# Kernel tuning notes

Hardware: AMD Instinct MI355X
Metric: run time of the kernel (lower is better)

## Reference

```python
"""Hybrid diffusion / flow-matching backbone layer over latent tokens with a context prefix.

One trunk layer (DEPTH of them, stacked weights) = two adaLN-modulated residual sub-layers:
  1) parallel token-mixer branches with sigmoid-gated merge (Griffin-style):
     - branch A: multi-head latent attention (DeepSeek-V3 style low-rank q / kv, decoupled
       rotary key with 2-D axial rotary over the latent grid, QK-norm); latent queries attend
       in one softmax to all latent keys + all context keys, context queries attend to context keys.
     - branch B: FNet Fourier mixing: Re(FFT2 over (positions, group channels)) per channel group,
       context and latent as separate sequences, then a linear map.
     One combined input projection feeds both branches and their gates; one output projection.
  2) expert-choice routed SwiGLU mixture of experts (16 experts, capacity factor 2), each
     sample's latent tokens (and each sample's context tokens) routed as their own set.
Inputs:  x (BATCH, SEQ, D_MODEL), c (BATCH, D_MODEL), ctx (BATCH, CTX_LEN, D_MODEL), c_ctx (D_MODEL,)
Output:  latent stream (BATCH, SEQ, D_MODEL)
"""
import jax, jax.numpy as jnp
from jax import lax

D_MODEL = 1024
BATCH = 32
SEQ = 2048
DEPTH = 1

GRID_W = 64
CTX_LEN = 256
MLA_HEADS = 8
QK_NOPE = 64
QK_ROPE = 32
QK_DIM = QK_NOPE + QK_ROPE
V_DIM = 64
Q_LORA = 384
KV_LORA = 256
ROPE_THETA = 10000.0
Q_BLOCK = 128
F_GROUPS = 4
F_GROUP_DIM = 128
D_F = F_GROUPS * F_GROUP_DIM
OFF_Q = 0
OFF_KV = OFF_Q + Q_LORA
OFF_KPE = OFF_KV + KV_LORA
OFF_F = OFF_KPE + QK_ROPE
OFF_GA = OFF_F + D_F
OFF_GB = OFF_GA + D_MODEL
N_IN = OFF_GB + D_MODEL
N_EXPERTS = 16
D_EXPERT = 512
CAPACITY_FACTOR = 2
EPS = 1e-6


def _rms(x, g):
    xf = x.astype(jnp.float32)
    y = xf * lax.rsqrt(jnp.mean(xf * xf, axis=-1, keepdims=True) + EPS)
    return (y * g.astype(jnp.float32)).astype(x.dtype)


def _modulate(h, shift, scale):
    return h * (1.0 + scale) + shift


def _axial_tables(pos_row, pos_col, dtype):
    half = QK_ROPE // 2
    n_freq = half // 2
    inv_freq = 1.0 / (ROPE_THETA ** (jnp.arange(n_freq, dtype=jnp.float32) / n_freq))

    def tab(pos):
        ang = pos.astype(jnp.float32)[:, None] * inv_freq[None, :]
        ang = jnp.concatenate([ang, ang], axis=-1)[None, :, None, :]
        return jnp.cos(ang).astype(dtype), jnp.sin(ang).astype(dtype)

    cr, sr = tab(pos_row)
    cc, scol = tab(pos_col)
    return cr, sr, cc, scol


def _rope_axis(x, cos, sin):
    x1, x2 = jnp.split(x, 2, axis=-1)
    return x * cos + jnp.concatenate([-x2, x1], axis=-1) * sin


def _rope_2d(x, tabs):
    cr, sr, cc, scol = tabs
    xr, xc = jnp.split(x, 2, axis=-1)
    return jnp.concatenate([_rope_axis(xr, cr, sr), _rope_axis(xc, cc, scol)], axis=-1)


def _mla_qkv(p, q_a_g, kv_a_g, w_q_up, w_kv_up, q_g, k_g, tabs):
    """p: combined projection (B, T, N_IN). Returns q, k (B,T,H,QK_DIM), v (B,T,H,V_DIM)."""
    B, T, _ = p.shape
    cq = _rms(p[..., OFF_Q:OFF_KV], q_a_g)
    ckv = _rms(p[..., OFF_KV:OFF_KPE], kv_a_g)
    k_pe = p[..., OFF_KPE:OFF_F]
    q = (cq @ w_q_up).reshape(B, T, MLA_HEADS, QK_DIM)
    kv = (ckv @ w_kv_up).reshape(B, T, MLA_HEADS, QK_NOPE + V_DIM)
    k_nope, v = kv[..., :QK_NOPE], kv[..., QK_NOPE:]
    k = jnp.concatenate([k_nope, jnp.broadcast_to(k_pe[:, :, None, :], (B, T, MLA_HEADS, QK_ROPE))], axis=-1)
    q = _rms(q, q_g)
    k = _rms(k, k_g)
    if tabs is not None:
        q = jnp.concatenate([q[..., :QK_NOPE], _rope_2d(q[..., QK_NOPE:], tabs)], axis=-1)
        k = jnp.concatenate([k[..., :QK_NOPE], _rope_2d(k[..., QK_NOPE:], tabs)], axis=-1)
    return q, k, v


def _attend_dense(q, k, v):
    s = jnp.einsum('bqhd,bkhd->bhqk', q, k, preferred_element_type=jnp.float32) * (QK_DIM ** -0.5)
    pr = jax.nn.softmax(s, axis=-1).astype(v.dtype)
    return jnp.einsum('bhqk,bkhd->bqhd', pr, v)


def _attend_latent(q, k_lat, v_lat, k_ctx, v_ctx):
    """Latent queries: one softmax over all latent keys + all context keys, swept in query blocks."""
    B, T, H, _ = q.shape
    k_all = jnp.concatenate([k_lat, k_ctx], axis=1)
    v_all = jnp.concatenate([v_lat, v_ctx], axis=1)
    nb = T // Q_BLOCK
    qb = jnp.moveaxis(q.reshape(B, nb, Q_BLOCK, H, QK_DIM), 1, 0)
    o = lax.map(lambda qi: _attend_dense(qi, k_all, v_all), qb)
    return jnp.moveaxis(o, 0, 1).reshape(B, T, H * V_DIM)


def _fourier(f):
    """Re(FFT2) over (positions, channels) of each channel group; f (B, T, D_F)."""
    B, T, _ = f.shape
    fg = f.reshape(B, T, F_GROUPS, F_GROUP_DIM).astype(jnp.float32)
    y = jnp.fft.fft2(fg, axes=(1, 3), norm="ortho").real
    return y.reshape(B, T, D_F).astype(f.dtype)


def _expert_choice(h, w_r, w_g, w_u, w_d):
    """Each expert picks its top-C tokens of each sample's set; h (B, T, D)."""
    B, T, D = h.shape
    cap = (CAPACITY_FACTOR * T) // N_EXPERTS
    logits = jnp.einsum('btd,de->bte', h, w_r, preferred_element_type=jnp.float32)
    aff = jax.nn.softmax(logits, axis=-1)
    gate, idx = lax.top_k(jnp.swapaxes(aff, 1, 2), cap)
    xe = jax.vmap(lambda hb, ib: hb[ib])(h, idx)
    a = jnp.einsum('becd,edf->becf', xe, w_g)
    u = jnp.einsum('becd,edf->becf', xe, w_u)
    ye = jnp.einsum('becf,efd->becd', jax.nn.silu(a) * u, w_d) * gate[..., None].astype(h.dtype)
    return jax.vmap(lambda yb, ib: jnp.zeros((T, D), yb.dtype).at[ib.reshape(-1)].add(yb.reshape(-1, D)))(ye, idx)


def _merge(p, attn_o, four_o, w_o_attn, w_fourier, w_out):
    ga = jax.nn.sigmoid(p[..., OFF_GA:OFF_GB])
    gb = jax.nn.sigmoid(p[..., OFF_GB:N_IN])
    return (ga * (attn_o @ w_o_attn) + gb * (four_o @ w_fourier)) @ w_out


def setup_inputs(seed: int = 0) -> dict:
    key = jax.random.key(seed)
    ks = jax.random.split(key, 24)
    L, D = DEPTH, D_MODEL

    def nrm(k, shape, fan_in, mult=1.0):
        return jax.random.normal(k, shape, jnp.float32) * (mult * fan_in ** -0.5)

    def gain(k, shape):
        return 1.0 + 0.02 * jax.random.normal(k, shape, jnp.float32)

    return {
        "x": jax.random.normal(ks[0], (BATCH, SEQ, D), jnp.float32),
        "c": jax.random.normal(ks[1], (BATCH, D), jnp.float32),
        "ctx": jax.random.normal(ks[2], (BATCH, CTX_LEN, D), jnp.float32),
        "c_ctx": 0.5 * jax.random.normal(ks[3], (D,), jnp.float32),
        "w_mod": nrm(ks[4], (L, D, 6 * D), D, 0.5),
        "b_mod": 0.02 * jax.random.normal(ks[5], (L, 6 * D), jnp.float32),
        "norm1_g": gain(ks[6], (L, D)),
        "w_in": nrm(ks[7], (L, D, N_IN), D),
        "q_a_norm_g": gain(ks[8], (L, Q_LORA)),
        "kv_a_norm_g": gain(ks[9], (L, KV_LORA)),
        "w_q_up": nrm(ks[10], (L, Q_LORA, MLA_HEADS * QK_DIM), Q_LORA),
        "w_kv_up": nrm(ks[11], (L, KV_LORA, MLA_HEADS * (QK_NOPE + V_DIM)), KV_LORA),
        "q_norm_g": gain(ks[12], (L, QK_DIM)),
        "k_norm_g": gain(ks[13], (L, QK_DIM)),
        "w_o_attn": nrm(ks[14], (L, MLA_HEADS * V_DIM, D), MLA_HEADS * V_DIM),
        "w_fourier": nrm(ks[15], (L, D_F, D), D_F),
        "w_out": nrm(ks[16], (L, D, D), D),
        "norm2_g": gain(ks[17], (L, D)),
        "w_router": nrm(ks[18], (L, D, N_EXPERTS), D),
        "w_e_gate": nrm(ks[19], (L, N_EXPERTS, D, D_EXPERT), D),
        "w_e_up": nrm(ks[20], (L, N_EXPERTS, D, D_EXPERT), D),
        "w_e_down": nrm(ks[21], (L, N_EXPERTS, D_EXPERT, D), D_EXPERT),
    }


def reference(x, c, ctx, c_ctx, w_mod, b_mod, norm1_g, w_in, q_a_norm_g, kv_a_norm_g,
              w_q_up, w_kv_up, q_norm_g, k_norm_g, w_o_attn, w_fourier, w_out, norm2_g,
              w_router, w_e_gate, w_e_up, w_e_down):
    T = x.shape[1]
    rows = T // GRID_W
    pos_row = jnp.repeat(jnp.arange(rows, dtype=jnp.int32), GRID_W)
    pos_col = jnp.tile(jnp.arange(GRID_W, dtype=jnp.int32), rows)
    tabs = _axial_tables(pos_row, pos_col, x.dtype)
    s_lat = jax.nn.silu(c)
    s_ctx = jax.nn.silu(c_ctx)

    for l in range(DEPTH):
        last = l == DEPTH - 1
        mod_l = (s_lat @ w_mod[l] + b_mod[l])[:, None, :]
        mod_c = s_ctx @ w_mod[l] + b_mod[l]
        sh1, sc1, g1, sh2, sc2, g2 = jnp.split(mod_l, 6, axis=-1)
        csh1, csc1, cg1, csh2, csc2, cg2 = jnp.split(mod_c, 6, axis=-1)

        h = _modulate(_rms(x, norm1_g[l]), sh1, sc1)
        hc = _modulate(_rms(ctx, norm1_g[l]), csh1, csc1)
        p = h @ w_in[l]
        pc = hc @ w_in[l]
        mla_w = (q_a_norm_g[l], kv_a_norm_g[l], w_q_up[l], w_kv_up[l], q_norm_g[l], k_norm_g[l])
        q, k, v = _mla_qkv(p, *mla_w, tabs)
        qc, kc, vc = _mla_qkv(pc, *mla_w, None)
        attn_lat = _attend_latent(q, k, v, kc, vc)
        four_lat = _fourier(p[..., OFF_F:OFF_GA])
        x = x + g1 * _merge(p, attn_lat, four_lat, w_o_attn[l], w_fourier[l], w_out[l])

        if not last:
            B = ctx.shape[0]
            attn_ctx = _attend_dense(qc, kc, vc).reshape(B, CTX_LEN, MLA_HEADS * V_DIM)
            four_ctx = _fourier(pc[..., OFF_F:OFF_GA])
            ctx = ctx + cg1 * _merge(pc, attn_ctx, four_ctx, w_o_attn[l], w_fourier[l], w_out[l])

        moe_w = (w_router[l], w_e_gate[l], w_e_up[l], w_e_down[l])
        h2 = _modulate(_rms(x, norm2_g[l]), sh2, sc2)
        x = x + g2 * _expert_choice(h2, *moe_w)
        if not last:
            hc2 = _modulate(_rms(ctx, norm2_g[l]), csh2, csc2)
            ctx = ctx + cg2 * _expert_choice(hc2, *moe_w)
    return x
```

## Files before the change

kernel.hip:

```cpp
#include <hip/hip_runtime.h>
#include <hip/hip_cooperative_groups.h>
#include <cstdio>
#include <cstring>
#include <cstdint>
namespace cg = cooperative_groups;

#define DI __device__ __forceinline__
typedef unsigned short bf16_t;
typedef short bf16x8 __attribute__((ext_vector_type(8)));
typedef float f32x16 __attribute__((ext_vector_type(16)));
#define MFMA(a, b, c) __builtin_amdgcn_mfma_f32_32x32x16_bf16((a), (b), (c), 0, 0, 0)

constexpr int NB = 32, SEQ = 2048, DM = 1024, NT = NB * SEQ, CTXL = 256, NC = NB * CTXL;
constexpr int NH = 8, QKD = 96, VD = 64, QL = 384, KVL = 256, NKEY = SEQ + CTXL;
constexpr int N_IN = 3232, NINP = 3328;
constexpr int NE = 16, DE = 512, CAP = 256;
constexpr float EPS = 1e-6f;
constexpr int LDQKV = 672, LDCKV = 288;
constexpr int NTH = 512, NWV = 8;
constexpr int SMEM_BYTES = 147456;

struct TJob {
  const float* src; bf16_t* dst; const float* scale;
  int K, ldS, n_off, n_cnt, dst_row0, mode, batch, tiles_n, tile_start, pad0;
// ... 9 lines not shown
  bf16_t *h, *pqkv, *pckv, *pf, *pg, *Q, *K, *Vt, *attn_o, *ABt, *four_o, *m, *h2, *hmid;
  float *aff, *gate;
  int* idx;
  int* inv;
  bf16_t* Y;
  TJob jobs[NJOBS];
  int n_ttiles, pad1;
};

typedef float f32x2v __attribute__((ext_vector_type(2)));
typedef __bf16 bf16x2v __attribute__((ext_vector_type(2)));
DI unsigned pk_bf16(float lo, float hi) { f32x2v v = {lo, hi}; bf16x2v b = __builtin_convertvector(v, bf16x2v); return __builtin_bit_cast(unsigned, b); }
DI int tid_() { int t = threadIdx.x; asm volatile("" : "+v"(t)); return t; }
DI float bf_lo(unsigned u) { return __uint_as_float(u << 16); }
DI float bf_hi(unsigned u) { return __uint_as_float(u & 0xffff0000u); }
DI bf16_t f2bf(float f) { return (bf16_t)(pk_bf16(f, 0.f) & 0xffffu); }
DI float sigmoidf_(float x) { return 1.f / (1.f + __expf(-x)); }
DI int crow(int i, int hh) { return (i & 3) + 8 * (i >> 2) + 4 * hh; }
DI float wave_sum(float v) {
#pragma unroll
  for (int o = 32; o >= 1; o >>= 1) v += __shfl_xor(v, o);
  return v;
}
DI f32x16 zero16() { f32x16 z;
#pragma unroll
  for (int i = 0; i < 16; ++i) z[i] = 0.f; return z; }
DI void wait_vm0() { asm volatile("s_waitcnt vmcnt(0)" ::: "memory"); }
DI void wait_lgkm0() { asm volatile("s_waitcnt lgkmcnt(0)" ::: "memory"); }
DI void bar_() { __builtin_amdgcn_s_barrier(); }
DI void lds_sync() { wait_lgkm0(); bar_(); }
#define GLDS(gp, lp) __builtin_amdgcn_global_load_lds((const unsigned*)(gp), (__attribute__((address_space(3))) unsigned*)(lp), 16, 0, 0)
#define SB_ __builtin_amdgcn_sched_barrier(0)

template <int TM, int TN, int WM, int WN, bool SUMSQ, class AF, class BF>
DI void gemm8(f32x16 (&acc)[TM][TN], AF arow, BF brow, int K, char* smem, float& sumsq) {
  constexpr int RA = 32 * TM * WM, RB = 32 * TN * WN;
  constexpr int LDR = 128, STAGE = (RA + RB) * LDR;
  static_assert(WM * WN == NWV, "waves");
  static_assert(2 * STAGE <= SMEM_BYTES, "smem");
  static_assert(RA <= 256 && RB <= 256 && RA % 32 == 0 && RB % 32 == 0, "shape");
  const int t = tid_(), lane = t & 63, w = t >> 6, r = lane & 31, hh = lane >> 5;
  const int wm = w % WM, wn = w / WM;
  const int row0 = t >> 3;
  const int c = (t & 7) ^ ((row0 >> 1) & 7);
  const bool a0v = row0 < RA, a1v = row0 + 64 < RA, a2v = row0 + 128 < RA, a3v = row0 + 192 < RA;
  const bool b0v = row0 < RB, b1v = row0 + 64 < RB, b2v = row0 + 128 < RB, b3v = row0 + 192 < RB;
  const bf16_t* pa0 = arow(a0v ? row0 : 0) + c * 8;
  const bf16_t* pa1 = arow(a1v ? row0 + 64 : 0) + c * 8;
  const bf16_t* pa2 = arow(a2v ? row0 + 128 : 0) + c * 8;
  const bf16_t* pa3 = arow(a3v ? row0 + 192 : 0) + c * 8;
  const bf16_t* pb0 = brow(b0v ? row0 : 0) + c * 8;
  const bf16_t* pb1 = brow(b1v ? row0 + 64 : 0) + c * 8;
  const bf16_t* pb2 = brow(b2v ? row0 + 128 : 0) + c * 8;
  const bf16_t* pb3 = brow(b3v ? row0 + 192 : 0) + c * 8;
  {
    char* l_ = smem + t * 16; char* m_ = l_ + RA * LDR;
    if (a0v) GLDS(pa0, l_); if (a1v) GLDS(pa1, l_ + 8192); if (a2v) GLDS(pa2, l_ + 16384); if (a3v) GLDS(pa3, l_ + 24576);
    if (b0v) GLDS(pb0, m_); if (b1v) GLDS(pb1, m_ + 8192); if (b2v) GLDS(pb2, m_ + 16384); if (b3v) GLDS(pb3, m_ + 24576);
  }
  wait_vm0(); bar_();
  const int nk = K >> 6;
  const int sw = (r >> 1) & 7;
  const int aoff = (wm * TM * 32 + r) * LDR, boff = RA * LDR + (wn * TN * 32 + r) * LDR;
  auto compute = [&](const char* cur, char* nxt, int ko, bool issue) {
    const char* As = cur + aoff;
    const char* Bs = cur + boff;
    char* l_ = nxt + t * 16; char* m_ = l_ + RA * LDR;
    bf16x8 a0[TM], b0[TN], a1[TM], b1[TN];
#define LOADF(A_, B_, ks) do { const int po_ = (((ks) * 2 + hh) ^ sw) * 16; \
      _Pragma("unroll") for (int tm = 0; tm < TM; ++tm) A_[tm] = *(const bf16x8*)(As + tm * 32 * LDR + po_); \
      _Pragma("unroll") for (int tn = 0; tn < TN; ++tn) B_[tn] = *(const bf16x8*)(Bs + tn * 32 * LDR + po_); } while (0)
#define MMF(A_, B_) do { if (SUMSQ) { uint4 u = __builtin_bit_cast(uint4, B_[0]); \
        float e0 = bf_lo(u.x), e1 = bf_hi(u.x), e2 = bf_lo(u.y), e3 = bf_hi(u.y), e4 = bf_lo(u.z), e5 = bf_hi(u.z), e6 = bf_lo(u.w), e7 = bf_hi(u.w); \
        sumsq += e0 * e0 + e1 * e1 + e2 * e2 + e3 * e3 + e4 * e4 + e5 * e5 + e6 * e6 + e7 * e7; } \
      _Pragma("unroll") for (int tm = 0; tm < TM; ++tm) _Pragma("unroll") for (int tn = 0; tn < TN; ++tn) acc[tm][tn] = MFMA(A_[tm], B_[tn], acc[tm][tn]); } while (0)
    LOADF(a0, b0, 0);
    LOADF(a1, b1, 1);
    SB_;
    if (issue) { if (a0v) GLDS(pa0 + ko, l_); if (a1v) GLDS(pa1 + ko, l_ + 8192); }
    SB_;
    __builtin_amdgcn_s_setprio(1);
    MMF(a0, b0);
    LOADF(a0, b0, 2);
    SB_;
    if (issue) { if (a2v) GLDS(pa2 + ko, l_ + 16384); if (a3v) GLDS(pa3 + ko, l_ + 24576); }
    SB_;
    MMF(a1, b1);
    LOADF(a1, b1, 3);
    SB_;
    if (issue) { if (b0v) GLDS(pb0 + ko, m_); if (b1v) GLDS(pb1 + ko, m_ + 8192); }
    SB_;
    MMF(a0, b0);
    SB_;
    if (issue) { if (b2v) GLDS(pb2 + ko, m_ + 16384); if (b3v) GLDS(pb3 + ko, m_ + 24576); }
    SB_;
    MMF(a1, b1);
    __builtin_amdgcn_s_setprio(0);
  };
  for (int kt = 0; kt < nk - 1; ++kt) {
    SB_;
    compute(smem + (kt & 1) * STAGE, smem + ((kt + 1) & 1) * STAGE, (kt + 1) * 64, true);
    SB_;
    wait_vm0(); bar_();
  }
  SB_;
  compute(smem + ((nk - 1) & 1) * STAGE, smem, 0, false);
  SB_;
  lds_sync();
}

template <int TM, int TN, int WM, int WN, class F>
DI void stage_tile(const f32x16 (&acc)[TM][TN], char* tile, int pitch, F f) {
  const int t = tid_(), lane = t & 63, w = t >> 6, r = lane & 31, hh = lane >> 5;
  const int wm = w % WM, wn = w / WM;
#pragma unroll
  for (int tm = 0; tm < TM; ++tm)
#pragma unroll
    for (int tn = 0; tn < TN; ++tn) {
      char* d = tile + (wn * TN * 32 + tn * 32 + r) * pitch + (wm * TM * 32 + tm * 32 + 4 * hh) * 2;
#pragma unroll
      for (int q = 0; q < 4; ++q) {
        uint2 o; o.x = pk_bf16(f(acc[tm][tn][4 * q]), f(acc[tm][tn][4 * q + 1])); o.y = pk_bf16(f(acc[tm][tn][4 * q + 2]), f(acc[tm][tn][4 * q + 3]));
        *(uint2*)(d + 16 * q) = o;
      }
    }
}
template <class RF>
DI void copy_tile(const char* tile, int pitch, int rows, int lch, RF dst, int ch0, int ch1) {
  const int t = tid_();
  const int total = rows << lch;
  for (int id = t; id < total; id += NTH) {
    const int row = id >> lch, ch = id & ((1 << lch) - 1);
    if (ch >= ch0 && ch < ch1) *(uint4*)(dst(row) + ch * 8) = *(const uint4*)(tile + row * pitch + ch * 16);
  }
}

DI void transpose_tile(const TJob& j, int tile, char* smem) {
  const int t = tid_();
  const int tpb = (j.K >> 6) * j.tiles_n;
  const int bi = tile / tpb, rem = tile % tpb;
  const int kt = rem / j.tiles_n, ntile = rem % j.tiles_n;
// ... 135 lines not shown
    const float* src0 = (R0 < NT) ? p.x + (size_t)R0 * DM : p.ctx + (size_t)(R0 - NT) * DM;
    const float* src1 = has1 ? ((R1 < NT) ? p.x + (size_t)R1 * DM : p.ctx + (size_t)(R1 - NT) * DM) : src0;
    const float* md0 = p.mod + ((R0 < NT) ? (R0 >> 11) : 32) * 6144;
    const float* md1 = p.mod + ((has1 && R1 < NT) ? (R1 >> 11) : 32) * 6144;
    float4 v0[4], v1[4]; float s0 = 0.f, s1 = 0.f;
#pragma unroll
    for (int i = 0; i < 4; ++i) { v0[i] = *(const float4*)(src0 + lane * 4 + 256 * i); v1[i] = *(const float4*)(src1 + lane * 4 + 256 * i); }
#pragma unroll
    for (int i = 0; i < 4; ++i) { s0 += v0[i].x * v0[i].x + v0[i].y * v0[i].y + v0[i].z * v0[i].z + v0[i].w * v0[i].w; s1 += v1[i].x * v1[i].x + v1[i].y * v1[i].y + v1[i].z * v1[i].z + v1[i].w * v1[i].w; }
    s0 = wave_sum(s0); s1 = wave_sum(s1);
    const float r0 = rsqrtf(s0 * (1.f / DM) + EPS), r1 = rsqrtf(s1 * (1.f / DM) + EPS);
#pragma unroll
    for (int i = 0; i < 4; ++i) {
      const int d = lane * 4 + 256 * i;
      const float4 g = *(const float4*)(p.norm1_g + d);
      {
        const float4 sh = *(const float4*)(md0 + d), sc = *(const float4*)(md0 + 1024 + d);
        uint2 o; o.x = pk_bf16(v0[i].x * r0 * g.x * (1.f + sc.x) + sh.x, v0[i].y * r0 * g.y * (1.f + sc.y) + sh.y);
        o.y = pk_bf16(v0[i].z * r0 * g.z * (1.f + sc.z) + sh.z, v0[i].w * r0 * g.w * (1.f + sc.w) + sh.w);
        *(uint2*)(p.h + (size_t)R0 * DM + d) = o;
      }
      if (has1) {
        const float4 sh = *(const float4*)(md1 + d), sc = *(const float4*)(md1 + 1024 + d);
        uint2 o; o.x = pk_bf16(v1[i].x * r1 * g.x * (1.f + sc.x) + sh.x, v1[i].y * r1 * g.y * (1.f + sc.y) + sh.y);
        o.y = pk_bf16(v1[i].z * r1 * g.z * (1.f + sc.z) + sh.z, v1[i].w * r1 * g.w * (1.f + sc.w) + sh.w);
        *(uint2*)(p.h + (size_t)R1 * DM + d) = o;
      }
    }
  }
}

DI void phase2(const Params& p, char* smem) {
  const int xcd = blockIdx.x & 7, jl = blockIdx.x >> 3, nl = gridDim.x >> 3;
  for (int L = jl; L < 416 + 8; L += nl) {
    int tokTile, ft; const bool lat = L < 416;
    if (lat) { const int tg = L / 104, rem = L % 104; ft = rem >> 3; tokTile = xcd * 32 + tg * 8 + (rem & 7); }
    else { const int u = L - 416; tokTile = 256 + xcd * 4 + (u >> 1); ft = 1 + (u & 1); }
    f32x16 acc[4][2];
#pragma unroll
    for (int a = 0; a < 4; ++a)
#pragma unroll
      for (int b = 0; b < 2; ++b) acc[a][b] = zero16();
    const bf16_t* Ab = p.WinT + (size_t)ft * 256 * DM;
    const bf16_t* Bb = p.h + (size_t)tokTile * 256 * DM;
    float dummy = 0.f;
    gemm8<4, 2, 2, 4, false>(acc, [&](int row) { return Ab + (size_t)row * DM; }, [&](int row) { return Bb + (size_t)row * DM; }, DM, smem, dummy);
    if (ft >= 5) stage_tile<4, 2, 2, 4>(acc, smem, 528, [](float v) { return sigmoidf_(v); });
    else stage_tile<4, 2, 2, 4>(acc, smem, 528, [](float v) { return v; });
    lds_sync();
    if (lat) {
      const size_t tok0 = (size_t)tokTile * 256;
      if (ft < 3) { bf16_t* base = p.pqkv + tok0 * LDQKV + ft * 256; copy_tile(smem, 528, 256, 5, [&](int row) { return base + (size_t)row * LDQKV; }, 0, ft == 2 ? 20 : 32); }
      else if (ft < 5) { bf16_t* base = p.pf + tok0 * 512 + (ft - 3) * 256; copy_tile(smem, 528, 256, 5, [&](int row) { return base + (size_t)row * 512; }, 0, 32); }
      else { bf16_t* base = p.pg + tok0 * 2048 + (ft - 5) * 256; copy_tile(smem, 528, 256, 5, [&](int row) { return base + (size_t)row * 2048; }, 0, 32); }
    } else {
      const size_t ct0 = (size_t)(tokTile - 256) * 256;
      bf16_t* base = p.pckv + ct0 * LDCKV + ft * 256 - 384;
      copy_tile(smem, 528, 256, 5, [&](int row) { return base + (size_t)row * LDCKV; }, ft == 1 ? 16 : 0, ft == 1 ? 32 : 20);
    }
    lds_sync();
  }
}

DI void rope_pair(float& x1, float& x2, const float* tab) { const float c = tab[0], s = tab[1]; const float a = x1 * c - x2 * s, b = x2 * c + x1 * s; x1 = a; x2 = b; }

DI void phase3(const Params& p, char* smem) {
  const int t = tid_(), lane = t & 63, w = t >> 6, r = lane & 31, hh = lane >> 5;
  const int nKV = 288, nQ = 256, nCh = 128;
  const int xcd = blockIdx.x & 7, jl = blockIdx.x >> 3, nl = gridDim.x >> 3;
  for (int it = jl; it < nKV + nQ + nCh; it += nl) {
    if (it < nKV) {
      const int tl_ = it >> 3, hd = it & 7;
      const bool lat = tl_ < 32;
      const bf16_t* Bb; int ldb; const bf16_t* kpeb;
      int b, key0;
      if (lat) { const int tokTile = xcd * 32 + tl_; Bb = p.pqkv + (size_t)tokTile * 256 * LDQKV + QL; ldb = LDQKV; kpeb = p.pqkv + (size_t)tokTile * 256 * LDQKV + 640; b = tokTile >> 3; key0 = (tokTile & 7) * 256; }
      else { const int ct = xcd * 4 + (tl_ - 32); Bb = p.pckv + (size_t)ct * 256 * LDCKV; ldb = LDCKV; kpeb = Bb + 256; b = ct; key0 = SEQ; }
      const bf16_t* Ab = p.WkvT + (size_t)hd * 128 * KVL;
      f32x16 acc[4][1];
#pragma unroll
      for (int a = 0; a < 4; ++a) acc[a][0] = zero16();
      float sumsq = 0.f;
      gemm8<4, 1, 1, 8, true>(acc, [&](int row) { return Ab + (size_t)row * KVL; }, [&](int row) { return Bb + (size_t)row * ldb; }, KVL, smem, sumsq);
      sumsq += __shfl_xor(sumsq, 32);
      const float ra = rsqrtf(sumsq * (1.f / KVL) + EPS);
      const int tl = w * 32 + r;
      const int key = key0 + tl;
      float kp[16];
#pragma unroll
      for (int q = 0; q < 4; ++q) {
        const uint2 u = *(const uint2*)(kpeb + (size_t)tl * ldb + 8 * q + 4 * hh);
        kp[4 * q + 0] = bf_lo(u.x); kp[4 * q + 1] = bf_hi(u.x); kp[4 * q + 2] = bf_lo(u.y); kp[4 * q + 3] = bf_hi(u.y);
      }
// ... 199 lines not shown
#pragma unroll
      for (int s2 = 0; s2 < 2; ++s2) {
        uint4 pu;
        pu.x = pk_bf16(s[t2][8 * s2 + 0], s[t2][8 * s2 + 1]); pu.y = pk_bf16(s[t2][8 * s2 + 2], s[t2][8 * s2 + 3]);
        pu.z = pk_bf16(s[t2][8 * s2 + 4], s[t2][8 * s2 + 5]); pu.w = pk_bf16(s[t2][8 * s2 + 6], s[t2][8 * s2 + 7]);
        const bf16x8 pb = __builtin_bit_cast(bf16x8, pu);
#pragma unroll
        for (int vt = 0; vt < 2; ++vt) {
          const char* vp = cur + KBYTES + (vt * 32 + r) * VROW + (t2 * 32 + 16 * s2 + 4 * hh) * 2;
          const uint2 lo = *(const uint2*)(vp), hi = *(const uint2*)(vp + 16);
          uint4 vu; vu.x = lo.x; vu.y = lo.y; vu.z = hi.x; vu.w = hi.y;
          o[vt] = MFMA(__builtin_bit_cast(bf16x8, vu), pb, o[vt]);
        }
      }
    SB_;
    if (more) { char* nxt = smem + ((kt + 1) & 1) * STAGE; ATT_STORE(nxt); }
    __syncthreads();
  }
  lrun += __shfl_xor(lrun, 32);
  const float inv = 1.f / lrun;
  const int b = bh >> 3, hd = bh & 7;
  bf16_t* od = p.attn_o + (size_t)(b * SEQ + qpos) * 512 + hd * 64;
#pragma unroll
  for (int vt = 0; vt < 2; ++vt)
#pragma unroll
    for (int q = 0; q < 4; ++q) {
      uint2 ou; ou.x = pk_bf16(o[vt][4 * q] * inv, o[vt][4 * q + 1] * inv); ou.y = pk_bf16(o[vt][4 * q + 2] * inv, o[vt][4 * q + 3] * inv);
      *(uint2*)(od + vt * 32 + 8 * q + 4 * hh) = ou;
    }
}

DI void phase4(const Params& p, char* smem) {
  const int t = tid_(), lane = t & 63, w = t >> 6, r = lane & 31, hh = lane >> 5;
  const int nDft = 72, nAtt = 256;
  const int xcd = blockIdx.x & 7, jl = blockIdx.x >> 3, nl = gridDim.x >> 3;
  for (int it = jl; it < nDft + nAtt; it += nl) {
    if (it < nDft) {
      const int bl = it / 18, rem = it % 18, ct = rem / 9, kt = rem % 9, b = xcd * 4 + bl;
      const int wm = w & 3, wn = w >> 2;
      const bf16_t* Ab = p.ABt + (size_t)(b * 512 + ct * 256) * 4096;
      const bf16_t* Cb = p.posM + (size_t)kt * 128 * 2048;
      const bf16_t* Sb = p.posM + (size_t)(1152 + kt * 128) * 2048;
      f32x16 acc1[2][2], acc2[2][2];
#pragma unroll
      for (int a = 0; a < 2; ++a)
#pragma unroll
        for (int c = 0; c < 2; ++c) { acc1[a][c] = zero16(); acc2[a][c] = zero16(); }
      float dummy = 0.f;
      gemm8<2, 2, 4, 2, false>(acc1, [&](int row) { return Ab + (size_t)row * 4096; }, [&](int row) { return Cb + (size_t)row * 2048; }, 2048, smem, dummy);
      gemm8<2, 2, 4, 2, false>(acc2, [&](int row) { return Ab + (size_t)row * 4096 + 2048; }, [&](int row) { return Sb + (size_t)row * 2048; }, 2048, smem, dummy);
      const float sc = 1.f / 512.f;
#pragma unroll
      for (int tm = 0; tm < 2; ++tm)
#pragma unroll
        for (int tn = 0; tn < 2; ++tn) {
          const int kpos = kt * 128 + wn * 64 + tn * 32 + r;
          const int moff = ct * 256 + wm * 64 + tm * 32 + 4 * hh;
          if (kpos <= 1024) {
            bf16_t* d = p.four_o + (size_t)(b * SEQ + kpos) * 512 + moff;
#pragma unroll
            for (int q = 0; q < 4; ++q) {
              uint2 ou; ou.x = pk_bf16((acc1[tm][tn][4 * q] - acc2[tm][tn][4 * q]) * sc, (acc1[tm][tn][4 * q + 1] - acc2[tm][tn][4 * q + 1]) * sc);
              ou.y = pk_bf16((acc1[tm][tn][4 * q + 2] - acc2[tm][tn][4 * q + 2]) * sc, (acc1[tm][tn][4 * q + 3] - acc2[tm][tn][4 * q + 3]) * sc);
              *(uint2*)(d + 8 * q) = ou;
            }
          }
          if (kpos >= 1 && kpos <= 1023) {
            bf16_t* d = p.four_o + (size_t)(b * SEQ + 2048 - kpos) * 512 + moff;
#pragma unroll
            for (int q = 0; q < 4; ++q) {
              uint2 ou; ou.x = pk_bf16((acc1[tm][tn][4 * q] + acc2[tm][tn][4 * q]) * sc, (acc1[tm][tn][4 * q + 1] + acc2[tm][tn][4 * q + 1]) * sc);
              ou.y = pk_bf16((acc1[tm][tn][4 * q + 2] + acc2[tm][tn][4 * q + 2]) * sc, (acc1[tm][tn][4 * q + 3] + acc2[tm][tn][4 * q + 3]) * sc);
              *(uint2*)(d + 8 * q) = ou;
            }
          }
        }
    } else {
      attn_item(p, xcd * 256 + (it - nDft), smem);
    }
  }
}

DI void phase5(const Params& p, char* smem) {
  const int t = tid_();
  const int xcd = blockIdx.x & 7, jl = blockIdx.x >> 3, nl = gridDim.x >> 3;
  for (int L = jl; L < 256; L += nl) {
    const int tokTile = xcd * 64 + (L >> 5) * 8 + (L & 7), nt = (L >> 3) & 3;
    f32x16 acc1[2][2], acc2[2][2];
#pragma unroll
    for (int a = 0; a < 2; ++a)
#pragma unroll
      for (int c = 0; c < 2; ++c) { acc1[a][c] = zero16(); acc2[a][c] = zero16(); }
    float dummy = 0.f;
    {
      const bf16_t* Ab = p.WoT + (size_t)nt * 256 * 512; const bf16_t* Bb = p.attn_o + (size_t)tokTile * 128 * 512;
      gemm8<2, 2, 4, 2, false>(acc1, [&](int row) { return Ab + (size_t)row * 512; }, [&](int row) { return Bb + (size_t)row * 512; }, 512, smem, dummy);
    }
    {
      const bf16_t* Ab = p.WfT + (size_t)nt * 256 * 512; const bf16_t* Bb = p.four_o + (size_t)tokTile * 128 * 512;
      gemm8<2, 2, 4, 2, false>(acc2, [&](int row) { return Ab + (size_t)row * 512; }, [&](int row) { return Bb + (size_t)row * 512; }, 512, smem, dummy);
    }
    {
      char* t1 = smem; char* t2 = smem + 128 * 528;
      stage_tile<2, 2, 4, 2>(acc1, t1, 528, [](float v) { return v; });
      stage_tile<2, 2, 4, 2>(acc2, t2, 528, [](float v) { return v; });
      lds_sync();
      const int ch = t & 31, r0 = t >> 5;
#pragma unroll
      for (int i = 0; i < 8; ++i) {
        const int row = r0 + 16 * i;
        const size_t tok = (size_t)tokTile * 128 + row;
// ... 133 lines not shown
    for (int q = 0; q < 32; ++q) u[q] = __float_as_uint(a[q * 64 + lane]);
    unsigned thr = 0;
    for (int bit = 30; bit >= 0; --bit) {
      const unsigned cand = thr | (1u << bit);
      int cnt = 0;
#pragma unroll
      for (int q = 0; q < 32; ++q) cnt += __popcll(__ballot(u[q] >= cand));
      if (cnt >= CAP) thr = cand;
    }
    int ngt = 0;
#pragma unroll
    for (int q = 0; q < 32; ++q) ngt += __popcll(__ballot(u[q] > thr));
    int cgt = 0, ceq = 0;
    int* io = p.idx + pr * CAP; float* go = p.gate + pr * CAP;
    int* iv = p.inv + (size_t)pr * SEQ;
#pragma unroll
    for (int q = 0; q < 32; ++q) {
      const bool gt = u[q] > thr, eq = u[q] == thr;
      const unsigned long long mg = __ballot(gt), me = __ballot(eq);
      const unsigned long long below = (1ull << lane) - 1ull;
      int myslot = -1;
      if (gt) { const int s = cgt + __popcll(mg & below); io[s] = q * 64 + lane; go[s] = __uint_as_float(u[q]); myslot = s; }
      if (eq) { const int s = ngt + ceq + __popcll(me & below); if (s < CAP) { io[s] = q * 64 + lane; go[s] = __uint_as_float(u[q]); myslot = s; } }
      iv[q * 64 + lane] = myslot;
      cgt += __popcll(mg); ceq += __popcll(me);
    }
  }
}

DI void phase9(const Params& p, char* smem) {
  const int t = tid_(), lane = t & 63, w = t >> 6, r = lane & 31, hh = lane >> 5;
  const int wm = w & 1, wn = w >> 1;
  const int xcd = blockIdx.x & 7, jl = blockIdx.x >> 3, nl = gridDim.x >> 3;
  for (int L = jl; L < 256; L += nl) {
    const int e = xcd * 2 + (L >> 7), rem = L & 127, ft = (rem >> 3) & 3, b = (rem >> 5) * 8 + (rem & 7);
    const int be = b * NE + e;
    const bf16_t* Ab = p.WguT + ((size_t)e * 1024 + ft * 256) * DM;
    const int* ib = p.idx + be * CAP;
    const bf16_t* hb = p.h2 + (size_t)b * SEQ * DM;
    f32x16 acc[4][2];
#pragma unroll
    for (int a = 0; a < 4; ++a)
#pragma unroll
      for (int c = 0; c < 2; ++c) acc[a][c] = zero16();
    float dummy = 0.f;
    gemm8<4, 2, 2, 4, false>(acc, [&](int row) { return Ab + (size_t)row * DM; }, [&](int row) { return hb + (size_t)ib[row] * DM; }, DM, smem, dummy);
#pragma unroll
    for (int tn = 0; tn < 2; ++tn)
#pragma unroll
      for (int pr = 0; pr < 2; ++pr) {
        char* d = smem + (wn * 64 + tn * 32 + r) * 272 + (wm * 64 + pr * 32 + 4 * hh) * 2;
#pragma unroll
        for (int q = 0; q < 4; ++q) {
          float v[4];
#pragma unroll
          for (int j = 0; j < 4; ++j) { const float g = acc[2 * pr][tn][4 * q + j], uu = acc[2 * pr + 1][tn][4 * q + j]; v[j] = g * sigmoidf_(g) * uu; }
          uint2 ou; ou.x = pk_bf16(v[0], v[1]); ou.y = pk_bf16(v[2], v[3]);
          *(uint2*)(d + 16 * q) = ou;
        }
      }
    lds_sync();
    bf16_t* hd_ = p.hmid + (size_t)be * CAP * DE + ft * 128;
    copy_tile(smem, 272, 256, 4, [&](int row) { return hd_ + (size_t)row * DE; }, 0, 16);
    lds_sync();
  }
}

DI void phase10(const Params& p, char* smem) {
  const int xcd = blockIdx.x & 7, jl = blockIdx.x >> 3, nl = gridDim.x >> 3;
  for (int L = jl; L < 256; L += nl) {
    const int e = xcd * 2 + (L >> 7), rem = L & 127, nt = (rem >> 3) & 3, b = (rem >> 5) * 8 + (rem & 7);
    const int be = b * NE + e;
    const bf16_t* Hb = p.hmid + (size_t)be * CAP * DE;
    const bf16_t* Wb = p.WdT + ((size_t)e * DM + nt * 256) * DE;
    f32x16 acc[4][2];
#pragma unroll
    for (int a = 0; a < 4; ++a)
#pragma unroll
      for (int c = 0; c < 2; ++c) acc[a][c] = zero16();
    float dummy = 0.f;
    gemm8<4, 2, 2, 4, false>(acc, [&](int row) { return Wb + (size_t)row * DE; }, [&](int row) { return Hb + (size_t)row * DE; }, DE, smem, dummy);
    stage_tile<4, 2, 2, 4>(acc, smem, 528, [](float v) { return v; });
    lds_sync();
    bf16_t* yb = p.Y + (size_t)be * CAP * DM + nt * 256;
    copy_tile(smem, 528, 256, 5, [&](int row) { return yb + (size_t)row * DM; }, 0, 32);
    lds_sync();
  }
}

DI void phase11(const Params& p) {
  const int t_ = tid_(); const int lane = t_ & 63, w = t_ >> 6;
  const int gw = blockIdx.x * NWV + w, nw = gridDim.x * NWV;
  for (int R = gw; R < NT; R += nw) {
    const int b = R >> 11, tq = R & 2047;
    const int myslot = (lane < NE) ? p.inv[((size_t)(b * NE + lane)) * SEQ + tq] : -1;
    unsigned long long mask = __ballot(myslot >= 0);
    if (mask == 0ull) continue;
    float4 a[4];
#pragma unroll
    for (int i = 0; i < 4; ++i) a[i] = make_float4(0.f, 0.f, 0.f, 0.f);
    while (mask) {
      const int e = __ffsll((long long)mask) - 1; mask &= mask - 1ull;
      const int slot = __shfl(myslot, e);
      const float g = p.gate[(b * NE + e) * CAP + slot];
      const bf16_t* y = p.Y + ((size_t)(b * NE + e) * CAP + slot) * DM + lane * 4;
#pragma unroll
      for (int i = 0; i < 4; ++i) {
        const uint2 u = *(const uint2*)(y + 256 * i);
        a[i].x += g * bf_lo(u.x); a[i].y += g * bf_hi(u.x); a[i].z += g * bf_lo(u.y); a[i].w += g * bf_hi(u.y);
      }
    }
    const float* g2 = p.mod + b * 6144 + 5120;
    float* o = p.out + (size_t)R * DM;
#pragma unroll
    for (int i = 0; i < 4; ++i) {
      const int d = lane * 4 + 256 * i;
      const float4 gv = *(const float4*)(g2 + d);
      float4 xv = *(float4*)(o + d);
      xv.x += gv.x * a[i].x; xv.y += gv.y * a[i].y; xv.z += gv.z * a[i].z; xv.w += gv.w * a[i].w;
      *(float4*)(o + d) = xv;
    }
  }
}

__global__ void __launch_bounds__(NTH, 2) mega_kernel(Params p) {
  cg::grid_group grid = cg::this_grid();
  __shared__ __attribute__((aligned(16))) char smem[SMEM_BYTES];
  phase0(p, smem);  grid.sync();
  phase1(p);        grid.sync();
  phase2(p, smem);  grid.sync();
  phase3(p, smem);  grid.sync();
  phase4(p, smem);  grid.sync();
  phase5(p, smem);  grid.sync();
  phase6(p, smem);  grid.sync();
  phase7(p, smem);  grid.sync();
  phase8(p);        grid.sync();
  phase9(p, smem);  grid.sync();
  phase10(p, smem); grid.sync();
  phase11(p);
}

static inline size_t align_up(size_t v, size_t a) { return (v + a - 1) / a * a; }

extern "C" void kernel_launch(void* const* d_in, const int* in_sizes, int n_in,
                              void* d_out, int out_size, void* d_ws, size_t ws_size,
                              hipStream_t stream) {
  static int grid_blocks = 0;
  if (!grid_blocks) {
    int dev = 0, cus = 0, per_cu = 0;
    (void)hipGetDevice(&dev);
    (void)hipDeviceGetAttribute(&cus, hipDeviceAttributeMultiprocessorCount, dev);
    (void)hipOccupancyMaxActiveBlocksPerMultiprocessor(&per_cu, mega_kernel, NTH, 0);
    if (per_cu > 1) per_cu = 1;
    if (per_cu < 1) per_cu = 1;
    grid_blocks = (cus * per_cu) & ~7;
    if (grid_blocks < 8) grid_blocks = 8;
  }
  Params p;
  memset(&p, 0, sizeof(p));
  p.x = (const float*)d_in[0]; p.c = (const float*)d_in[1]; p.ctx = (const float*)d_in[2]; p.c_ctx = (const float*)d_in[3];
  p.w_mod = (const float*)d_in[4]; p.b_mod = (const float*)d_in[5]; p.norm1_g = (const float*)d_in[6];
  const float* w_in = (const float*)d_in[7];
  const float* q_a_g = (const float*)d_in[8];
  const float* kv_a_g = (const float*)d_in[9];
  const float* w_q_up = (const float*)d_in[10];
  const float* w_kv_up = (const float*)d_in[11];
  p.q_norm_g = (const float*)d_in[12]; p.k_norm_g = (const float*)d_in[13];
  const float* w_o_attn = (const float*)d_in[14];
  const float* w_fourier = (const float*)d_in[15];
  const float* w_out = (const float*)d_in[16];
  p.norm2_g = (const float*)d_in[17]; p.w_router = (const float*)d_in[18];
// ... 62 lines not shown
```

Baseline: 3.681 ms.

## Prefetch next tile's first K-stage during GEMM epilogue in persistent phases

The GEMM helper can now issue the first K-slab loads for the block's next work item during its final compute step, so the next tile's prologue load is skipped. The epilogue staging buffer moves to a separate shared-memory region and is written in two halves so it does not collide with the prefetched stage. This is applied in the input-projection and both expert GEMM phases. The DFT phase also gets a separate reduction for one row, replacing an extra tile. A REPMASK macro is added for repeating phases when timing, and it is off by default. The aim is to hide per-tile load latency, at the cost of extra LDS round trips and barriers in the epilogue.

```diff
diff --git a/kernel.hip b/kernel.hip
--- a/kernel.hip
+++ b/kernel.hip
@@ -65,8 +65,9 @@
 #define GLDS(gp, lp) __builtin_amdgcn_global_load_lds((const unsigned*)(gp), (__attribute__((address_space(3))) unsigned*)(lp), 16, 0, 0)
 #define SB_ __builtin_amdgcn_sched_barrier(0)
 
-template <int TM, int TN, int WM, int WN, bool SUMSQ, class AF, class BF>
-DI void gemm8(f32x16 (&acc)[TM][TN], AF arow, BF brow, int K, char* smem, float& sumsq) {
+constexpr int EPI_OFF = 65536;
+template <int TM, int TN, int WM, int WN, bool SUMSQ, class AF, class BF, class AFN, class BFN>
+DI void gemm8x(f32x16 (&acc)[TM][TN], AF arow, BF brow, int K, char* smem, float& sumsq, bool pre, bool hasNext, AFN arowN, BFN browN) {
   constexpr int RA = 32 * TM * WM, RB = 32 * TN * WN;
   constexpr int LDR = 128, STAGE = (RA + RB) * LDR;
   static_assert(WM * WN == NWV, "waves");
@@ -86,7 +87,7 @@
   const bf16_t* pb1 = brow(b1v ? row0 + 64 : 0) + c * 8;
   const bf16_t* pb2 = brow(b2v ? row0 + 128 : 0) + c * 8;
   const bf16_t* pb3 = brow(b3v ? row0 + 192 : 0) + c * 8;
-  {
+  if (!pre) {
     char* l_ = smem + t * 16; char* m_ = l_ + RA * LDR;
     if (a0v) GLDS(pa0, l_); if (a1v) GLDS(pa1, l_ + 8192); if (a2v) GLDS(pa2, l_ + 16384); if (a3v) GLDS(pa3, l_ + 24576);
     if (b0v) GLDS(pb0, m_); if (b1v) GLDS(pb1, m_ + 8192); if (b2v) GLDS(pb2, m_ + 16384); if (b3v) GLDS(pb3, m_ + 24576);
@@ -95,7 +96,8 @@
   const int nk = K >> 6;
   const int sw = (r >> 1) & 7;
   const int aoff = (wm * TM * 32 + r) * LDR, boff = RA * LDR + (wn * TN * 32 + r) * LDR;
-  auto compute = [&](const char* cur, char* nxt, int ko, bool issue) {
+  auto compute = [&](const char* cur, char* nxt, bool issue, const bf16_t* q0, const bf16_t* q1, const bf16_t* q2, const bf16_t* q3,
+                     const bf16_t* s0, const bf16_t* s1, const bf16_t* s2, const bf16_t* s3) {
     const char* As = cur + aoff;
     const char* Bs = cur + boff;
     char* l_ = nxt + t * 16; char* m_ = l_ + RA * LDR;
@@ -110,36 +112,63 @@
     LOADF(a0, b0, 0);
     LOADF(a1, b1, 1);
     SB_;
-    if (issue) { if (a0v) GLDS(pa0 + ko, l_); if (a1v) GLDS(pa1 + ko, l_ + 8192); }
+    if (issue) { if (a0v) GLDS(q0, l_); if (a1v) GLDS(q1, l_ + 8192); }
     SB_;
     __builtin_amdgcn_s_setprio(1);
     MMF(a0, b0);
     LOADF(a0, b0, 2);
     SB_;
-    if (issue) { if (a2v) GLDS(pa2 + ko, l_ + 16384); if (a3v) GLDS(pa3 + ko, l_ + 24576); }
+    if (issue) { if (a2v) GLDS(q2, l_ + 16384); if (a3v) GLDS(q3, l_ + 24576); }
     SB_;
     MMF(a1, b1);
     LOADF(a1, b1, 3);
     SB_;
-    if (issue) { if (b0v) GLDS(pb0 + ko, m_); if (b1v) GLDS(pb1 + ko, m_ + 8192); }
+    if (issue) { if (b0v) GLDS(s0, m_); if (b1v) GLDS(s1, m_ + 8192); }
     SB_;
     MMF(a0, b0);
     SB_;
-    if (issue) { if (b2v) GLDS(pb2 + ko, m_ + 16384); if (b3v) GLDS(pb3 + ko, m_ + 24576); }
+    if (issue) { if (b2v) GLDS(s2, m_ + 16384); if (b3v) GLDS(s3, m_ + 24576); }
     SB_;
     MMF(a1, b1);
     __builtin_amdgcn_s_setprio(0);
   };
   for (int kt = 0; kt < nk - 1; ++kt) {
     SB_;
-    compute(smem + (kt & 1) * STAGE, smem + ((kt + 1) & 1) * STAGE, (kt + 1) * 64, true);
+    const int ko = (kt + 1) * 64;
+    compute(smem + (kt & 1) * STAGE, smem + ((kt + 1) & 1) * STAGE, true, pa0 + ko, pa1 + ko, pa2 + ko, pa3 + ko, pb0 + ko, pb1 + ko, pb2 + ko, pb3 + ko);
     SB_;
     wait_vm0(); bar_();
   }
-  SB_;
-  compute(smem + ((nk - 1) & 1) * STAGE, smem, 0, false);
-  SB_;
-  lds_sync();
+  {
+    const bf16_t *q0 = pa0, *q1 = pa0, *q2 = pa0, *q3 = pa0, *s0 = pa0, *s1 = pa0, *s2 = pa0, *s3 = pa0;
+    if (hasNext) {
+      q0 = arowN(a0v ? row0 : 0) + c * 8; q1 = arowN(a1v ? row0 + 64 : 0) + c * 8; q2 = arowN(a2v ? row0 + 128 : 0) + c * 8; q3 = arowN(a3v ? row0 + 192 : 0) + c * 8;
+      s0 = browN(b0v ? row0 : 0) + c * 8; s1 = browN(b1v ? row0 + 64 : 0) + c * 8; s2 = browN(b2v ? row0 + 128 : 0) + c * 8; s3 = browN(b3v ? row0 + 192 : 0) + c * 8;
+    }
+    SB_;
+    compute(smem + ((nk - 1) & 1) * STAGE, smem, hasNext, q0, q1, q2, q3, s0, s1, s2, s3);
+    SB_;
+    lds_sync();
+  }
+}
+template <int TM, int TN, int WM, int WN, bool SUMSQ, class AF, class BF>
+DI void gemm8(f32x16 (&acc)[TM][TN], AF arow, BF brow, int K, char* smem, float& sumsq) {
+  gemm8x<TM, TN, WM, WN, SUMSQ>(acc, arow, brow, K, smem, sumsq, false, false, arow, brow);
+}
+template <int TM, int WM, int WN, int TNSEL, class F>
+DI void stage_half(const f32x16 (&acc)[TM][2], char* tile, int pitch, F f) {
+  const int t = tid_(), lane = t & 63, w = t >> 6, r = lane & 31, hh = lane >> 5;
+  const int wm = w % WM, wn = w / WM;
+#pragma unroll
+  for (int tm = 0; tm < TM; ++tm) {
+    char* d = tile + (wn * 32 + r) * pitch + (wm * TM * 32 + tm * 32 + 4 * hh) * 2;
+#pragma unroll
+    for (int q = 0; q < 4; ++q) {
+      const f32x16& a = acc[tm][TNSEL];
+      uint2 o; o.x = pk_bf16(f(a[4 * q]), f(a[4 * q + 1])); o.y = pk_bf16(f(a[4 * q + 2]), f(a[4 * q + 3]));
+      *(uint2*)(d + 16 * q) = o;
+    }
+  }
 }
 
 template <int TM, int TN, int WM, int WN, class F>
@@ -341,10 +370,17 @@
 
 DI void phase2(const Params& p, char* smem) {
   const int xcd = blockIdx.x & 7, jl = blockIdx.x >> 3, nl = gridDim.x >> 3;
+  auto decode = [&](int L, int& tokTile, int& ft) {
+    if (L < 416) { const int tg = L / 104, rem = L % 104; ft = rem >> 3; tokTile = xcd * 32 + tg * 8 + (rem & 7); }
+    else { const int u = L - 416; tokTile = 256 + xcd * 4 + (u >> 1); ft = 1 + (u & 1); }
+  };
+  bool pre = false;
   for (int L = jl; L < 416 + 8; L += nl) {
-    int tokTile, ft; const bool lat = L < 416;
-    if (lat) { const int tg = L / 104, rem = L % 104; ft = rem >> 3; tokTile = xcd * 32 + tg * 8 + (rem & 7); }
-    else { const int u = L - 416; tokTile = 256 + xcd * 4 + (u >> 1); ft = 1 + (u & 1); }
+    int tokTile, ft, tokTileN = 0, ftN = 0;
+    decode(L, tokTile, ft);
+    const bool lat = L < 416;
+    const int Ln = L + nl; const bool hasNext = Ln < 416 + 8;
+    if (hasNext) decode(Ln, tokTileN, ftN);
     f32x16 acc[4][2];
 #pragma unroll
     for (int a = 0; a < 4; ++a)
@@ -352,22 +388,33 @@
       for (int b = 0; b < 2; ++b) acc[a][b] = zero16();
     const bf16_t* Ab = p.WinT + (size_t)ft * 256 * DM;
     const bf16_t* Bb = p.h + (size_t)tokTile * 256 * DM;
+    const bf16_t* AbN = p.WinT + (size_t)ftN * 256 * DM;
+    const bf16_t* BbN = p.h + (size_t)tokTileN * 256 * DM;
     float dummy = 0.f;
-    gemm8<4, 2, 2, 4, false>(acc, [&](int row) { return Ab + (size_t)row * DM; }, [&](int row) { return Bb + (size_t)row * DM; }, DM, smem, dummy);
-    if (ft >= 5) stage_tile<4, 2, 2, 4>(acc, smem, 528, [](float v) { return sigmoidf_(v); });
-    else stage_tile<4, 2, 2, 4>(acc, smem, 528, [](float v) { return v; });
-    lds_sync();
+    gemm8x<4, 2, 2, 4, false>(acc, [&](int row) { return Ab + (size_t)row * DM; }, [&](int row) { return Bb + (size_t)row * DM; }, DM, smem, dummy,
+                              pre, hasNext, [&](int row) { return AbN + (size_t)row * DM; }, [&](int row) { return BbN + (size_t)row * DM; });
+    pre = hasNext;
+    char* tile = smem + EPI_OFF;
+    bf16_t* base; int ld, c0 = 0, c1 = 32;
     if (lat) {
       const size_t tok0 = (size_t)tokTile * 256;
-      if (ft < 3) { bf16_t* base = p.pqkv + tok0 * LDQKV + ft * 256; copy_tile(smem, 528, 256, 5, [&](int row) { return base + (size_t)row * LDQKV; }, 0, ft == 2 ? 20 : 32); }
-      else if (ft < 5) { bf16_t* base = p.pf + tok0 * 512 + (ft - 3) * 256; copy_tile(smem, 528, 256, 5, [&](int row) { return base + (size_t)row * 512; }, 0, 32); }
-      else { bf16_t* base = p.pg + tok0 * 2048 + (ft - 5) * 256; copy_tile(smem, 528, 256, 5, [&](int row) { return base + (size_t)row * 2048; }, 0, 32); }
+      if (ft < 3) { base = p.pqkv + tok0 * LDQKV + ft * 256; ld = LDQKV; if (ft == 2) c1 = 20; }
+      else if (ft < 5) { base = p.pf + tok0 * 512 + (ft - 3) * 256; ld = 512; }
+      else { base = p.pg + tok0 * 2048 + (ft - 5) * 256; ld = 2048; }
     } else {
       const size_t ct0 = (size_t)(tokTile - 256) * 256;
-      bf16_t* base = p.pckv + ct0 * LDCKV + ft * 256 - 384;
-      copy_tile(smem, 528, 256, 5, [&](int row) { return base + (size_t)row * LDCKV; }, ft == 1 ? 16 : 0, ft == 1 ? 32 : 20);
-    }
+      base = p.pckv + ct0 * LDCKV + ft * 256 - 384; ld = LDCKV;
+      if (ft == 1) c0 = 16; else c1 = 20;
+    }
+    if (ft >= 5) stage_half<4, 2, 4, 0>(acc, tile, 528, [](float v) { return sigmoidf_(v); });
+    else stage_half<4, 2, 4, 0>(acc, tile, 528, [](float v) { return v; });
     lds_sync();
+    copy_tile(tile, 528, 128, 5, [&](int rl) { return base + (size_t)((rl >> 5) * 64 + (rl & 31)) * ld; }, c0, c1);
+    lds_sync();
+    if (ft >= 5) stage_half<4, 2, 4, 1>(acc, tile, 528, [](float v) { return sigmoidf_(v); });
+    else stage_half<4, 2, 4, 1>(acc, tile, 528, [](float v) { return v; });
+    lds_sync();
+    copy_tile(tile, 528, 128, 5, [&](int rl) { return base + (size_t)((rl >> 5) * 64 + 32 + (rl & 31)) * ld; }, c0, c1);
   }
 }
 
@@ -633,11 +680,11 @@
 
 DI void phase4(const Params& p, char* smem) {
   const int t = tid_(), lane = t & 63, w = t >> 6, r = lane & 31, hh = lane >> 5;
-  const int nDft = 72, nAtt = 256;
+  const int nDft = 64, nAlt = 4, nAtt = 256;
   const int xcd = blockIdx.x & 7, jl = blockIdx.x >> 3, nl = gridDim.x >> 3;
-  for (int it = jl; it < nDft + nAtt; it += nl) {
+  for (int it = jl; it < nDft + nAlt + nAtt; it += nl) {
     if (it < nDft) {
-      const int bl = it / 18, rem = it % 18, ct = rem / 9, kt = rem % 9, b = xcd * 4 + bl;
+      const int bl = it >> 4, rem = it & 15, ct = rem >> 3, kt = rem & 7, b = xcd * 4 + bl;
       const int wm = w & 3, wn = w >> 2;
       const bf16_t* Ab = p.ABt + (size_t)(b * 512 + ct * 256) * 4096;
       const bf16_t* Cb = p.posM + (size_t)kt * 128 * 2048;
@@ -676,8 +723,21 @@
             }
           }
         }
+    } else if (it < nDft + nAlt) {
+      const int b = xcd * 4 + (it - nDft);
+      for (int m = w; m < 512; m += NWV) {
+        const bf16_t* rowp = p.ABt + (size_t)(b * 512 + m) * 4096 + lane * 8;
+        float sacc = 0.f;
+#pragma unroll
+        for (int i = 0; i < 4; ++i) {
+          const uint4 u = *(const uint4*)(rowp + 512 * i);
+          sacc += (bf_lo(u.x) - bf_hi(u.x)) + (bf_lo(u.y) - bf_hi(u.y)) + (bf_lo(u.z) - bf_hi(u.z)) + (bf_lo(u.w) - bf_hi(u.w));
+        }
+        sacc = wave_sum(sacc);
+        if (lane == 0) p.four_o[(size_t)(b * SEQ + 1024) * 512 + m] = f2bf(sacc * (1.f / 512.f));
+      }
     } else {
-      attn_item(p, xcd * 256 + (it - nDft), smem);
+      attn_item(p, xcd * 256 + (it - nDft - nAlt), smem);
     }
   }
 }
@@ -877,24 +937,35 @@
   const int t = tid_(), lane = t & 63, w = t >> 6, r = lane & 31, hh = lane >> 5;
   const int wm = w & 1, wn = w >> 1;
   const int xcd = blockIdx.x & 7, jl = blockIdx.x >> 3, nl = gridDim.x >> 3;
+  auto decode = [&](int L, int& e, int& ft, int& b) { e = xcd * 2 + (L >> 7); const int rem = L & 127; ft = (rem >> 3) & 3; b = (rem >> 5) * 8 + (rem & 7); };
+  bool pre = false;
   for (int L = jl; L < 256; L += nl) {
-    const int e = xcd * 2 + (L >> 7), rem = L & 127, ft = (rem >> 3) & 3, b = (rem >> 5) * 8 + (rem & 7);
+    int e, ft, b, eN = 0, ftN = 0, bN = 0;
+    decode(L, e, ft, b);
+    const int Ln = L + nl; const bool hasNext = Ln < 256;
+    if (hasNext) decode(Ln, eN, ftN, bN);
     const int be = b * NE + e;
     const bf16_t* Ab = p.WguT + ((size_t)e * 1024 + ft * 256) * DM;
     const int* ib = p.idx + be * CAP;
     const bf16_t* hb = p.h2 + (size_t)b * SEQ * DM;
+    const bf16_t* AbN = p.WguT + ((size_t)eN * 1024 + ftN * 256) * DM;
+    const int* ibN = p.idx + (bN * NE + eN) * CAP;
+    const bf16_t* hbN = p.h2 + (size_t)bN * SEQ * DM;
     f32x16 acc[4][2];
 #pragma unroll
     for (int a = 0; a < 4; ++a)
 #pragma unroll
       for (int c = 0; c < 2; ++c) acc[a][c] = zero16();
     float dummy = 0.f;
-    gemm8<4, 2, 2, 4, false>(acc, [&](int row) { return Ab + (size_t)row * DM; }, [&](int row) { return hb + (size_t)ib[row] * DM; }, DM, smem, dummy);
+    gemm8x<4, 2, 2, 4, false>(acc, [&](int row) { return Ab + (size_t)row * DM; }, [&](int row) { return hb + (size_t)ib[row] * DM; }, DM, smem, dummy,
+                              pre, hasNext, [&](int row) { return AbN + (size_t)row * DM; }, [&](int row) { return hbN + (size_t)ibN[row] * DM; });
+    pre = hasNext;
+    char* tile = smem + EPI_OFF;
 #pragma unroll
     for (int tn = 0; tn < 2; ++tn)
 #pragma unroll
       for (int pr = 0; pr < 2; ++pr) {
-        char* d = smem + (wn * 64 + tn * 32 + r) * 272 + (wm * 64 + pr * 32 + 4 * hh) * 2;
+        char* d = tile + (wn * 64 + tn * 32 + r) * 272 + (wm * 64 + pr * 32 + 4 * hh) * 2;
 #pragma unroll
         for (int q = 0; q < 4; ++q) {
           float v[4];
@@ -906,30 +977,42 @@
       }
     lds_sync();
     bf16_t* hd_ = p.hmid + (size_t)be * CAP * DE + ft * 128;
-    copy_tile(smem, 272, 256, 4, [&](int row) { return hd_ + (size_t)row * DE; }, 0, 16);
-    lds_sync();
+    copy_tile(tile, 272, 256, 4, [&](int row) { return hd_ + (size_t)row * DE; }, 0, 16);
   }
 }
 
 DI void phase10(const Params& p, char* smem) {
   const int xcd = blockIdx.x & 7, jl = blockIdx.x >> 3, nl = gridDim.x >> 3;
+  auto decode = [&](int L, int& e, int& nt, int& b) { e = xcd * 2 + (L >> 7); const int rem = L & 127; nt = (rem >> 3) & 3; b = (rem >> 5) * 8 + (rem & 7); };
+  bool pre = false;
   for (int L = jl; L < 256; L += nl) {
-    const int e = xcd * 2 + (L >> 7), rem = L & 127, nt = (rem >> 3) & 3, b = (rem >> 5) * 8 + (rem & 7);
+    int e, nt, b, eN = 0, ntN = 0, bN = 0;
+    decode(L, e, nt, b);
+    const int Ln = L + nl; const bool hasNext = Ln < 256;
+    if (hasNext) decode(Ln, eN, ntN, bN);
     const int be = b * NE + e;
     const bf16_t* Hb = p.hmid + (size_t)be * CAP * DE;
     const bf16_t* Wb = p.WdT + ((size_t)e * DM + nt * 256) * DE;
+    const bf16_t* HbN = p.hmid + (size_t)(bN * NE + eN) * CAP * DE;
+    const bf16_t* WbN = p.WdT + ((size_t)eN * DM + ntN * 256) * DE;
     f32x16 acc[4][2];
 #pragma unroll
     for (int a = 0; a < 4; ++a)
 #pragma unroll
       for (int c = 0; c < 2; ++c) acc[a][c] = zero16();
     float dummy = 0.f;
-    gemm8<4, 2, 2, 4, false>(acc, [&](int row) { return Wb + (size_t)row * DE; }, [&](int row) { return Hb + (size_t)row * DE; }, DE, smem, dummy);
-    stage_tile<4, 2, 2, 4>(acc, smem, 528, [](float v) { return v; });
+    gemm8x<4, 2, 2, 4, false>(acc, [&](int row) { return Wb + (size_t)row * DE; }, [&](int row) { return Hb + (size_t)row * DE; }, DE, smem, dummy,
+                              pre, hasNext, [&](int row) { return WbN + (size_t)row * DE; }, [&](int row) { return HbN + (size_t)row * DE; });
+    pre = hasNext;
+    char* tile = smem + EPI_OFF;
+    bf16_t* yb = p.Y + (size_t)be * CAP * DM + nt * 256;
+    stage_half<4, 2, 4, 0>(acc, tile, 528, [](float v) { return v; });
     lds_sync();
-    bf16_t* yb = p.Y + (size_t)be * CAP * DM + nt * 256;
-    copy_tile(smem, 528, 256, 5, [&](int row) { return yb + (size_t)row * DM; }, 0, 32);
+    copy_tile(tile, 528, 128, 5, [&](int rl) { return yb + (size_t)((rl >> 5) * 64 + (rl & 31)) * DM; }, 0, 32);
     lds_sync();
+    stage_half<4, 2, 4, 1>(acc, tile, 528, [](float v) { return v; });
+    lds_sync();
+    copy_tile(tile, 528, 128, 5, [&](int rl) { return yb + (size_t)((rl >> 5) * 64 + 32 + (rl & 31)) * DM; }, 0, 32);
   }
 }
 
@@ -971,17 +1054,21 @@
 __global__ void __launch_bounds__(NTH, 2) mega_kernel(Params p) {
   cg::grid_group grid = cg::this_grid();
   __shared__ __attribute__((aligned(16))) char smem[SMEM_BYTES];
-  phase0(p, smem);  grid.sync();
-  phase1(p);        grid.sync();
-  phase2(p, smem);  grid.sync();
-  phase3(p, smem);  grid.sync();
-  phase4(p, smem);  grid.sync();
-  phase5(p, smem);  grid.sync();
-  phase6(p, smem);  grid.sync();
-  phase7(p, smem);  grid.sync();
-  phase8(p);        grid.sync();
-  phase9(p, smem);  grid.sync();
-  phase10(p, smem); grid.sync();
+#ifndef REPMASK
+#define REPMASK 0
+#endif
+#define RUNPH(k, call) for (int rep_ = 0; rep_ < (((REPMASK) >> (k)) & 1) + 1; ++rep_) { call; grid.sync(); }
+  RUNPH(0, phase0(p, smem))
+  RUNPH(1, phase1(p))
+  RUNPH(2, phase2(p, smem))
+  RUNPH(3, phase3(p, smem))
+  RUNPH(4, phase4(p, smem))
+  RUNPH(5, phase5(p, smem))
+  RUNPH(6, phase6(p, smem))
+  RUNPH(7, phase7(p, smem))
+  RUNPH(8, phase8(p))
+  RUNPH(9, phase9(p, smem))
+  RUNPH(10, phase10(p, smem))
   phase11(p);
 }
 
```

Measured after the change: 3.624 ms. About the same (-1.5%).
